# Performance work log

Measured on AMD Instinct MI355X. Metric: run time of the kernel, lower is better.

The kernel has to match this reference:

```python
"""One layer of a bidirectional hybrid encoder trunk with parallel head groups.

Inputs:
  x : (BATCH, SEQ, D_MODEL) float32 residual stream
  p : (DEPTH, BATCH, SEQ, PLE_DIM) float32 per-layer input embeddings
  plus per-layer parameters stacked on a leading DEPTH axis.
Output: (BATCH, SEQ, D_MODEL).

Per layer: h_n = RMSNorm(h); one combined input projection of h_n is split into
  [attention q | k | v | attention gate | SSM input u | SSM gate].
  Group A: 8-head / 2-kv-head grouped-query attention, per-head RMS-normalised
    q and k, 2-D axial rotary positions (row = t // GRID_W, col = t % GRID_W),
    bidirectional, evaluated in 128-query blocks; output * silu(gate_A).
  Group B: bidirectional S5-style complex-diagonal SSM, 64 channel groups of 16
    channels, each group driving a 64-dim complex state (MIMO), ZOH discretised,
    forward + backward associative scans summed, y = Re(C x) + D u, then
    GELU + GLU; output * silu(gate_B).
  Concatenate both groups -> single output projection -> residual add.
  Per-layer embedding: h += sigmoid(RMSNorm(h) W_g) * (p[i] W_p).
Final RMSNorm.
"""
import jax, jax.numpy as jnp
from jax import lax
import numpy as np

D_MODEL = 2048
BATCH = 2
SEQ = 4096
DEPTH = 1

GRID_W = 64
PLE_DIM = 256
D_ATTN = 1024
N_HEADS = 8
N_KV_HEADS = 2
HEAD_DIM = D_ATTN // N_HEADS
ROPE_THETA = 10000.0
Q_BLOCK = 128
D_SSM = 1024
SSM_GROUP = 16
N_SSM_GROUPS = D_SSM // SSM_GROUP
SSM_STATE = 64
DT_MIN = 0.001
DT_MAX = 0.1
D_MIX = D_ATTN + D_SSM
D_KV = N_KV_HEADS * HEAD_DIM
IN_SPLITS = (D_ATTN, D_KV, D_KV, D_ATTN, D_SSM, D_SSM)
D_IN = sum(IN_SPLITS)
EPS = 1e-6


def rms_norm(x, g):
    xf = x.astype(jnp.float32)
    y = xf * lax.rsqrt(jnp.mean(xf * xf, axis=-1, keepdims=True) + EPS)
    return (y * g.astype(jnp.float32)).astype(x.dtype)


def _rotate(x, ang):
    x1, x2 = jnp.split(x, 2, axis=-1)
    c = jnp.cos(ang)[None, :, None, :]
    s = jnp.sin(ang)[None, :, None, :]
    return jnp.concatenate([x1 * c - x2 * s, x2 * c + x1 * s], axis=-1)


def axial_rope(x, ang_row, ang_col):
    xf = x.astype(jnp.float32)
    half = x.shape[-1] // 2
    out = jnp.concatenate([_rotate(xf[..., :half], ang_row),
                           _rotate(xf[..., half:], ang_col)], axis=-1)
    return out.astype(x.dtype)


def grid_angles(L):
    rows_n = L // GRID_W
    rows = jnp.repeat(jnp.arange(rows_n), GRID_W).astype(jnp.float32)
    cols = jnp.tile(jnp.arange(GRID_W), rows_n).astype(jnp.float32)
    n_freq = HEAD_DIM // 4
    inv_freq = ROPE_THETA ** (-jnp.arange(n_freq, dtype=jnp.float32) / n_freq)
    return rows[:, None] * inv_freq[None, :], cols[:, None] * inv_freq[None, :]


def block_attention(q, k, v):
    bsz, L, H, Dh = q.shape
    kv = k.shape[2]
    rep = H // kv
    nb = L // Q_BLOCK
    scale = Dh ** -0.5
    qb = q.reshape(bsz, nb, Q_BLOCK, kv, rep, Dh).transpose(1, 0, 2, 3, 4, 5)

    def one_block(qblk):
        s = jnp.einsum('bqkrd,bskd->bkrqs', qblk, k).astype(jnp.float32) * scale
        pr = jax.nn.softmax(s, axis=-1).astype(v.dtype)
        return jnp.einsum('bkrqs,bskd->bqkrd', pr, v)

    o = lax.map(one_block, qb)
    return o.transpose(1, 0, 2, 3, 4, 5).reshape(bsz, L, H * Dh)


def _lin_combine(e1, e2):
    a1, b1 = e1
    a2, b2 = e2
    return a1 * a2, a2 * b1 + b2


def s5_bidirectional(u, a_re, a_im, log_dt, b_re, b_im, c_re, c_im, d):
    bsz, L, _ = u.shape
    ug = u.astype(jnp.float32).reshape(bsz, L, N_SSM_GROUPS, SSM_GROUP)
    uc = ug.astype(jnp.complex64)
    y = d.astype(jnp.float32).reshape(N_SSM_GROUPS, SSM_GROUP) * ug
    for direction in range(2):
        lam = lax.complex(jnp.minimum(a_re[direction].astype(jnp.float32), -1e-4),
                          a_im[direction].astype(jnp.float32))
        dt = jnp.exp(log_dt[direction].astype(jnp.float32))[:, None]
        lam_bar = jnp.exp(lam * dt)
        bmat = lax.complex(b_re[direction].astype(jnp.float32),
                           b_im[direction].astype(jnp.float32))
        b_bar = ((lam_bar - 1.0) / lam)[..., None] * bmat
        bu = jnp.einsum('blgh,gph->blgp', uc, b_bar)
        a = jnp.broadcast_to(lam_bar, bu.shape)
        _, xs = lax.associative_scan(_lin_combine, (a, bu), axis=1,
                                     reverse=(direction == 1))
        cmat = lax.complex(c_re[direction].astype(jnp.float32),
                           c_im[direction].astype(jnp.float32))
        y = y + jnp.real(jnp.einsum('blgp,ghp->blgh', xs, cmat))
    return y.reshape(bsz, L, D_SSM)


def setup_inputs(seed: int = 0) -> dict:
    key = jax.random.key(seed)
    ks = jax.random.split(key, 24)
    f32 = jnp.float32
    G, P, H = N_SSM_GROUPS, SSM_STATE, SSM_GROUP
    nrm = lambda k, shape, s: jax.random.normal(k, shape, f32) * s
    x = jax.random.normal(ks[0], (BATCH, SEQ, D_MODEL), f32)
    p = jax.random.normal(ks[1], (DEPTH, BATCH, SEQ, PLE_DIM), f32)
    norm_mix = 1.0 + nrm(ks[2], (DEPTH, D_MODEL), 0.02)
    w_in = nrm(ks[3], (DEPTH, D_MODEL, D_IN), D_MODEL ** -0.5)
    q_norm = 1.0 + nrm(ks[4], (DEPTH, HEAD_DIM), 0.02)
    k_norm = 1.0 + nrm(ks[5], (DEPTH, HEAD_DIM), 0.02)
    ssm_a_re = -0.5 + nrm(ks[6], (DEPTH, 2, G, P), 0.01)
    ssm_a_im = (np.pi * jnp.arange(P, dtype=f32))[None, None, None, :] + nrm(ks[7], (DEPTH, 2, G, P), 0.01)
    ssm_log_dt = jax.random.uniform(ks[8], (DEPTH, 2, G), f32,
                                    minval=float(np.log(DT_MIN)), maxval=float(np.log(DT_MAX)))
    ssm_b_re = nrm(ks[9], (DEPTH, 2, G, P, H), (0.5 / H) ** 0.5)
    ssm_b_im = nrm(ks[10], (DEPTH, 2, G, P, H), (0.5 / H) ** 0.5)
    ssm_c_re = nrm(ks[11], (DEPTH, 2, G, H, P), (0.5 / P) ** 0.5)
    ssm_c_im = nrm(ks[12], (DEPTH, 2, G, H, P), (0.5 / P) ** 0.5)
    ssm_d = nrm(ks[13], (DEPTH, D_SSM), 1.0)
    w_glu = nrm(ks[14], (DEPTH, D_SSM, 2 * D_SSM), D_SSM ** -0.5)
    b_glu = nrm(ks[15], (DEPTH, 2 * D_SSM), 0.01)
    w_out = nrm(ks[16], (DEPTH, D_MIX, D_MODEL), D_MIX ** -0.5)
    norm_ple = 1.0 + nrm(ks[17], (DEPTH, D_MODEL), 0.02)
    w_ple_gate = nrm(ks[18], (DEPTH, D_MODEL, D_MODEL), D_MODEL ** -0.5)
    w_ple_proj = nrm(ks[19], (DEPTH, PLE_DIM, D_MODEL), PLE_DIM ** -0.5)
    norm_final = 1.0 + nrm(ks[20], (D_MODEL,), 0.02)
    return {"x": x, "p": p, "norm_mix": norm_mix, "w_in": w_in,
            "q_norm": q_norm, "k_norm": k_norm,
            "ssm_a_re": ssm_a_re, "ssm_a_im": ssm_a_im, "ssm_log_dt": ssm_log_dt,
            "ssm_b_re": ssm_b_re, "ssm_b_im": ssm_b_im,
            "ssm_c_re": ssm_c_re, "ssm_c_im": ssm_c_im, "ssm_d": ssm_d,
            "w_glu": w_glu, "b_glu": b_glu, "w_out": w_out,
            "norm_ple": norm_ple, "w_ple_gate": w_ple_gate, "w_ple_proj": w_ple_proj,
            "norm_final": norm_final}


def reference(x, p, norm_mix, w_in, q_norm, k_norm, ssm_a_re, ssm_a_im, ssm_log_dt,
              ssm_b_re, ssm_b_im, ssm_c_re, ssm_c_im, ssm_d, w_glu, b_glu, w_out,
              norm_ple, w_ple_gate, w_ple_proj, norm_final):
    bsz, L, _ = x.shape
    ang_row, ang_col = grid_angles(L)
    split_idx = list(np.cumsum(IN_SPLITS)[:-1])
    h = x
    for i in range(DEPTH):
        hn = rms_norm(h, norm_mix[i])
        z = hn @ w_in[i]
        q, k, v, gate_a, u, gate_s = jnp.split(z, split_idx, axis=-1)

        q = q.reshape(bsz, L, N_HEADS, HEAD_DIM)
        k = k.reshape(bsz, L, N_KV_HEADS, HEAD_DIM)
        v = v.reshape(bsz, L, N_KV_HEADS, HEAD_DIM)
        q = axial_rope(rms_norm(q, q_norm[i]), ang_row, ang_col)
        k = axial_rope(rms_norm(k, k_norm[i]), ang_row, ang_col)
        y_attn = block_attention(q, k, v) * jax.nn.silu(gate_a)

        y_ssm = s5_bidirectional(u, ssm_a_re[i], ssm_a_im[i], ssm_log_dt[i],
                                 ssm_b_re[i], ssm_b_im[i], ssm_c_re[i], ssm_c_im[i],
                                 ssm_d[i])
        y_ssm = jax.nn.gelu(y_ssm).astype(x.dtype)
        glu = y_ssm @ w_glu[i] + b_glu[i]
        y_ssm = glu[..., :D_SSM] * jax.nn.sigmoid(glu[..., D_SSM:])
        y_ssm = y_ssm * jax.nn.silu(gate_s)

        h = h + jnp.concatenate([y_attn, y_ssm], axis=-1) @ w_out[i]

        gate = jax.nn.sigmoid(rms_norm(h, norm_ple[i]) @ w_ple_gate[i])
        h = h + gate * (p[i] @ w_ple_proj[i])
    return rms_norm(h, norm_final)
```

## Files before the change

kernel.hip:

```cpp
#include <hip/hip_runtime.h>
#include <hip/hip_cooperative_groups.h>
#include <cstdio>
#include <cstdint>
namespace cg = cooperative_groups;

#define LAS __attribute__((address_space(3)))
typedef unsigned short bf16_t;
typedef short bf16x8 __attribute__((ext_vector_type(8)));
typedef short s16x4 __attribute__((ext_vector_type(4)));
typedef float f32x4 __attribute__((ext_vector_type(4)));
typedef float f32x16 __attribute__((ext_vector_type(16)));
typedef unsigned u32x4 __attribute__((ext_vector_type(4)));
typedef unsigned u32x2 __attribute__((ext_vector_type(2)));

constexpr int T = 8192, SEQ = 4096, DM = 2048, DIN = 4608, DATT = 1024, DKV = 256, DSSM = 1024, PLE = 256;
constexpr int NG = 64, NCH = T / 16;
constexpr float EPS = 1e-6f;
#ifndef PH_MASK
#define PH_MASK 0xff
#endif
#ifndef GLDS_AUX
#define GLDS_AUX 0
#endif
#ifndef REP_MASK
// ... 470 lines not shown
namespace att {
constexpr int D = 128, NW = 8, QBLK = 32, KVBLK = 64;
constexpr float SCALE = 0.088388347648318440f;
constexpr float THR = 8.f;
constexpr int LDQ = DATT, LDK = DKV;
constexpr size_t SHM_V = KVBLK * D * 2, SHM_K = KVBLK * D * 2, SHM_ATTN = 2 * SHM_V + 2 * SHM_K + NW * 64 * 4;
#define KSWZ(row, colB) ((row) * 256 + ((colB) ^ (((row) & 7) << 4)))
#define SBAR() __builtin_amdgcn_sched_barrier(0)
__device__ __forceinline__ int crow(int r, int hi) { return (r & 3) + 8 * (r >> 2) + 4 * hi; }
__device__ __forceinline__ void partialSM(f32x16& p0, f32x16& p1, float& m_reg, float& mn, float& alpha) {
  constexpr float C = SCALE * 1.4426950408889634f;
  float pmax = p0[0]; for (int r = 1; r < 16; ++r) pmax = fmaxf(pmax, p0[r]); for (int r = 0; r < 16; ++r) pmax = fmaxf(pmax, p1[r]);
  { auto rr = __builtin_amdgcn_permlane32_swap(__float_as_uint(pmax), __float_as_uint(pmax), false, false);
    pmax = fmaxf(__uint_as_float(rr[0]), __uint_as_float(rr[1])); }
  if (__builtin_expect(__all(pmax - m_reg <= THR / SCALE), 1)) { mn = m_reg; alpha = 1.f; }
  else { mn = fmaxf(m_reg, pmax); alpha = __builtin_amdgcn_exp2f((m_reg - mn) * C); m_reg = mn; }
  float mnC = -mn * C;
  for (int r = 0; r < 16; ++r) p0[r] = fmaf(p0[r], C, mnC); for (int r = 0; r < 16; ++r) p1[r] = fmaf(p1[r], C, mnC);
  for (int r = 0; r < 16; ++r) p0[r] = __builtin_amdgcn_exp2f(p0[r]);
}
__device__ __forceinline__ void finishSM(f32x16& p0, f32x16& p1, float alpha, float& l_reg, bf16x8& pa0, bf16x8& pa1, bf16x8& pa2, bf16x8& pa3) {
  for (int r = 0; r < 16; ++r) p1[r] = __builtin_amdgcn_exp2f(p1[r]);
  float ps = 0; for (int r = 0; r < 16; ++r) ps += p0[r]; for (int r = 0; r < 16; ++r) ps += p1[r];
  { auto rr = __builtin_amdgcn_permlane32_swap(__float_as_uint(ps), __float_as_uint(ps), false, false);
    ps = __uint_as_float(rr[0]) + __uint_as_float(rr[1]); }
  l_reg = l_reg * alpha + ps;
#define PK4(P, BASE, OUT) do { unsigned a0 = cvt_pk_bf16(P[BASE + 0], P[BASE + 1]), a1 = cvt_pk_bf16(P[BASE + 2], P[BASE + 3]);   \
    unsigned b0 = cvt_pk_bf16(P[BASE + 4], P[BASE + 5]), b1 = cvt_pk_bf16(P[BASE + 6], P[BASE + 7]);                              \
    auto r0 = __builtin_amdgcn_permlane32_swap(a0, b0, false, false); auto r1 = __builtin_amdgcn_permlane32_swap(a1, b1, false, false); \
    u32x4 w = {r0[0], r1[0], r0[1], r1[1]}; OUT = *reinterpret_cast<bf16x8*>(&w); } while (0)
  PK4(p0, 0, pa0); PK4(p0, 8, pa1); PK4(p1, 0, pa2); PK4(p1, 8, pa3);
#undef PK4
}
__device__ __forceinline__ void qkt(f32x16& p0, f32x16& p1, const bf16_t* Ks, const bf16x8* qr, int r32, int hi) {
  p0 = f32x16{}; p1 = f32x16{};
  for (int d0 = 0; d0 < 8; ++d0) { int cb = (d0 * 16 + hi * 8) * 2;
    bf16x8 b0 = *reinterpret_cast<const bf16x8*>((const char*)Ks + KSWZ(r32, cb));
    bf16x8 b1 = *reinterpret_cast<const bf16x8*>((const char*)Ks + KSWZ(32 + r32, cb));
    p0 = __builtin_amdgcn_mfma_f32_32x32x16_bf16(b0, qr[d0], p0, 0, 0, 0);
    p1 = __builtin_amdgcn_mfma_f32_32x32x16_bf16(b1, qr[d0], p1, 0, 0, 0); }
}
__device__ __forceinline__ int v_st(int k, int c) { const int kk = (k & ~0xC) | ((k & 4) << 1) | ((k & 8) >> 1); return ((kk >> 3) * 4 + (c >> 5)) * 512 + ((kk & 7) * 32 + (c & 31)) * 2; }
__device__ __forceinline__ int v_rd_base(int lane) { return ((lane & 3) << 3) | (((lane >> 2) & 3) << 6) | (((lane >> 4) & 1) << 5) | (((lane >> 5) & 1) << 8); }
constexpr int v_rd_off(int d0, int ks, int half) { return d0 * 512 + ks * 4096 + half * 2048; }
template <int OFF> __device__ __forceinline__ s16x4 tr_read(int vb) {
  s16x4 r; asm volatile("ds_read_b64_tr_b16 %0, %1 offset:%2" : "=&v"(r) : "v"(vb), "i"(OFF) : "memory"); return r;
}
template <int D0> __device__ __forceinline__ void pv_one(f32x16& od, int vb, bf16x8 pa0, bf16x8 pa1, bf16x8 pa2, bf16x8 pa3) {
  const s16x4 l0 = tr_read<v_rd_off(D0, 0, 0)>(vb), h0 = tr_read<v_rd_off(D0, 0, 1)>(vb), l1 = tr_read<v_rd_off(D0, 1, 0)>(vb), h1 = tr_read<v_rd_off(D0, 1, 1)>(vb);
  const s16x4 l2 = tr_read<v_rd_off(D0, 2, 0)>(vb), h2 = tr_read<v_rd_off(D0, 2, 1)>(vb), l3 = tr_read<v_rd_off(D0, 3, 0)>(vb), h3 = tr_read<v_rd_off(D0, 3, 1)>(vb);
  asm volatile("s_waitcnt lgkmcnt(0)" ::: "memory"); SBAR();
#define PK(L, H) (bf16x8){L[0], L[1], L[2], L[3], H[0], H[1], H[2], H[3]}
  od = __builtin_amdgcn_mfma_f32_32x32x16_bf16(pa0, PK(l0, h0), od, 0, 0, 0);
  od = __builtin_amdgcn_mfma_f32_32x32x16_bf16(pa1, PK(l1, h1), od, 0, 0, 0);
  od = __builtin_amdgcn_mfma_f32_32x32x16_bf16(pa2, PK(l2, h2), od, 0, 0, 0);
  od = __builtin_amdgcn_mfma_f32_32x32x16_bf16(pa3, PK(l3, h3), od, 0, 0, 0);
#undef PK
}
__device__ __forceinline__ void pv_d0(f32x16* o, int vb, bf16x8 pa0, bf16x8 pa1, bf16x8 pa2, bf16x8 pa3) {
  pv_one<0>(o[0], vb, pa0, pa1, pa2, pa3); pv_one<1>(o[1], vb, pa0, pa1, pa2, pa3); pv_one<2>(o[2], vb, pa0, pa1, pa2, pa3); pv_one<3>(o[3], vb, pa0, pa1, pa2, pa3);
}
__device__ __forceinline__ void attn_dense_body(const bf16_t* __restrict__ Qb, const bf16_t* __restrict__ Kh, const bf16_t* __restrict__ Vh,
                                                const bf16_t* __restrict__ Gb, bf16_t* __restrict__ Yb, int seq, char* lds, const int wid) {
  const int lane = lane_id_opaque(), tid = wid * 64 + lane, r32 = lane & 31, hi = lane >> 5;
  bf16_t* V_lds = (bf16_t*)lds; bf16_t* K_lds = (bf16_t*)(lds + 2 * SHM_V);
  float* ws = (float*)(lds + 2 * SHM_V + 2 * SHM_K) + wid * 64; float* li_l = ws; float* al_l = ws + 32;
  float m_reg = -1e30f, l_reg = 0; f32x16 o[4] = {}; bf16x8 qr[8];
  const bf16_t* Qw = Qb + (long)(wid * QBLK + r32) * LDQ + hi * 8;
#pragma unroll
  for (int d0 = 0; d0 < 8; ++d0) qr[d0] = __builtin_nontemporal_load(reinterpret_cast<const bf16x8*>(Qw + d0 * 16));
  const int sr = tid >> 4, sc = (tid & 15) * 8, vst0 = v_st(sr, sc), vst1 = v_st(32 + sr, sc);
  const int vb0 = (int)(uintptr_t)V_lds + v_rd_base(lane);
  struct { bf16x8 vs0, vs1, ks0, ks1; } sr_[2];
#define SLOAD(i, k0) do { sr_[i].vs0 = *reinterpret_cast<const bf16x8*>(&Vh[(long)((k0) + sr) * LDK + sc]); sr_[i].vs1 = *reinterpret_cast<const bf16x8*>(&Vh[(long)((k0) + 32 + sr) * LDK + sc]); \
    sr_[i].ks0 = *reinterpret_cast<const bf16x8*>(&Kh[(long)((k0) + sr) * LDK + sc]); sr_[i].ks1 = *reinterpret_cast<const bf16x8*>(&Kh[(long)((k0) + 32 + sr) * LDK + sc]); } while (0)
#define SWRITE(b, i) do { *(bf16x8*)((char*)V_lds + (b) * SHM_V + vst0) = sr_[i].vs0;          \
    *(bf16x8*)((char*)V_lds + (b) * SHM_V + vst1) = sr_[i].vs1; int kc = sc * 2;               \
    *(bf16x8*)((char*)K_lds + (b) * SHM_K + KSWZ(sr, kc)) = sr_[i].ks0;                       \
    *(bf16x8*)((char*)K_lds + (b) * SHM_K + KSWZ(32 + sr, kc)) = sr_[i].ks1; } while (0)
#define SWAIT() asm volatile("s_waitcnt vmcnt(4)" ::: "memory")
#define RESC(a) do { if (__any((a) < 1.f)) { if (hi == 0) al_l[r32] = (a); asm volatile("s_waitcnt lgkmcnt(0)" ::: "memory"); \
    for (int d = 0; d < 4; ++d) for (int r = 0; r < 16; ++r) o[d][r] *= al_l[crow(r, hi)]; } } while (0)
  f32x16 pA0, pA1, pB0, pB1; float mnA, mnB, alA, alB; bf16x8 pa0, pa1, pa2, pa3; const int NT = seq / KVBLK;
  constexpr int SE = 0, SO = 1;
  SLOAD(SE, 0); asm volatile("s_waitcnt vmcnt(0)" ::: "memory"); SWRITE(0, SE); __syncthreads();
  qkt(pA0, pA1, K_lds, qr, r32, hi); partialSM(pA0, pA1, m_reg, mnA, alA);
  SLOAD(SO, KVBLK); if (2 < NT) SLOAD(SE, 2 * KVBLK);
  SWAIT(); SWRITE(1, SO); __syncthreads();
  for (int j = 1; j + 1 < NT; j += 2) {
    SBAR(); qkt(pB0, pB1, (bf16_t*)((char*)K_lds + SHM_K), qr, r32, hi);
    finishSM(pA0, pA1, alA, l_reg, pa0, pa1, pa2, pa3); SBAR();
    SLOAD(SO, (j + 2) * KVBLK); SBAR();
    pv_d0(o, vb0, pa0, pa1, pa2, pa3); partialSM(pB0, pB1, m_reg, mnB, alB);
    __syncthreads(); SWAIT(); SWRITE(0, SE);
    RESC(alB); __syncthreads();
    SBAR(); qkt(pA0, pA1, K_lds, qr, r32, hi);
    finishSM(pB0, pB1, alB, l_reg, pa0, pa1, pa2, pa3); SBAR();
    if (j + 3 < NT) SLOAD(SE, (j + 3) * KVBLK); SBAR();
    pv_d0(o, vb0 + (int)SHM_V, pa0, pa1, pa2, pa3); partialSM(pA0, pA1, m_reg, mnA, alA);
    __syncthreads(); SWAIT(); SWRITE(1, SO);
    RESC(alA); __syncthreads();
  }
  SBAR(); qkt(pB0, pB1, (bf16_t*)((char*)K_lds + SHM_K), qr, r32, hi);
  finishSM(pA0, pA1, alA, l_reg, pa0, pa1, pa2, pa3); SBAR();
  pv_d0(o, vb0, pa0, pa1, pa2, pa3); partialSM(pB0, pB1, m_reg, mnB, alB);
  __syncthreads(); RESC(alB);
  finishSM(pB0, pB1, alB, l_reg, pa0, pa1, pa2, pa3); SBAR();
  pv_d0(o, vb0 + (int)SHM_V, pa0, pa1, pa2, pa3);
  if (hi == 0) li_l[r32] = l_reg; asm volatile("s_waitcnt lgkmcnt(0)" ::: "memory");
  float rli[16];
#pragma unroll
  for (int r = 0; r < 16; ++r) rli[r] = __builtin_amdgcn_rcpf(li_l[crow(r, hi)]);
  bf16_t* Yw = Yb + (long)(wid * QBLK) * DM; const bf16_t* Gw = Gb + (long)(wid * QBLK) * DATT;
  __syncthreads();
  bf16_t* stg = (bf16_t*)(lds + wid * 8192);
#pragma unroll
  for (int r = 0; r < 16; ++r) { const int orow = crow(r, hi);
#pragma unroll
    for (int d0 = 0; d0 < 4; ++d0) stg[orow * 128 + d0 * 32 + r32] = (bf16_t)f2bf(o[d0][r] * rli[r]); }
  asm volatile("s_waitcnt lgkmcnt(0)" ::: "memory");
  const int l2 = lane_id_opaque();
#pragma unroll
  for (int i = 0; i < 8; ++i) { const int q = l2 + 64 * i, row = q >> 4, c8 = (q & 15) * 8;
    const u32x4 v = *(const u32x4*)(stg + row * 128 + c8); const u32x4 gg = __builtin_nontemporal_load((const u32x4*)(Gw + (unsigned)(row * DATT + c8)));
    u32x4 w; w.x = pk2(bflo(v.x) * bflo(gg.x), bfhi(v.x) * bfhi(gg.x)); w.y = pk2(bflo(v.y) * bflo(gg.y), bfhi(v.y) * bfhi(gg.y));
    w.z = pk2(bflo(v.z) * bflo(gg.z), bfhi(v.z) * bfhi(gg.z)); w.w = pk2(bflo(v.w) * bflo(gg.w), bfhi(v.w) * bfhi(gg.w));
    *(u32x4*)(Yw + (unsigned)(row * DM + c8)) = w; }
  __syncthreads();
#undef SLOAD
#undef SWRITE
#undef SWAIT
#undef RESC
}
#undef SBAR
}

__device__ __forceinline__ void p0_transpose_item(const float* W, int K, int N, bf16_t* WT, int wt_row0, const float* kscale, LAS float* scr, int k0, int n0, int lane) {
#pragma unroll
    for (int i = 0; i < 32; ++i) { const int kk = 2 * i + (lane >> 5); float v = W[(size_t)(k0 + kk) * N + n0 + (lane & 31)]; if (kscale) v *= kscale[k0 + kk]; scr[kk * 33 + (lane & 31)] = v; }
    LDS_WAIT(); asm volatile("" ::: "memory");
    const int c = lane & 7;
#pragma unroll
    for (int j = 0; j < 4; ++j) { const int n = (lane >> 3) + 8 * j; const LAS float* s = scr + (8 * c) * 33 + n;
        u32x4 o; o.x = pk2(s[0 * 33], s[1 * 33]); o.y = pk2(s[2 * 33], s[3 * 33]); o.z = pk2(s[4 * 33], s[5 * 33]); o.w = pk2(s[6 * 33], s[7 * 33]);
        *(u32x4*)(WT + (size_t)(wt_row0 + n) * K + k0 + 8 * c) = o; }
    LDS_WAIT(); asm volatile("" ::: "memory");
}

struct TrItem { const float* W; bf16_t* WT; const float* kscale; int K, N, wt_row0, k0, n0; };
__device__ __forceinline__ void p0_tr_load(const TrItem& d, float (&v)[32], int lane) {
#pragma unroll
    for (int i = 0; i < 32; ++i) { const int kk = 2 * i + (lane >> 5); v[i] = __builtin_nontemporal_load(d.W + (size_t)(d.k0 + kk) * d.N + d.n0 + (lane & 31)); }
    if (d.kscale) {
#pragma unroll
        for (int i = 0; i < 32; ++i) { const int kk = 2 * i + (lane >> 5); v[i] *= d.kscale[d.k0 + kk]; } }
}
__device__ __forceinline__ void p0_tr_store(const TrItem& d, const float (&v)[32], LAS float* scr, int lane) {
#pragma unroll
    for (int i = 0; i < 32; ++i) { const int kk = 2 * i + (lane >> 5); scr[kk * 33 + (lane & 31)] = v[i]; }
    LDS_WAIT(); asm volatile("" ::: "memory");
    const int c = lane & 7;
#pragma unroll
    for (int j = 0; j < 4; ++j) { const int n = (lane >> 3) + 8 * j; const LAS float* s = scr + (8 * c) * 33 + n;
        u32x4 o; o.x = pk2(s[0 * 33], s[1 * 33]); o.y = pk2(s[2 * 33], s[3 * 33]); o.z = pk2(s[4 * 33], s[5 * 33]); o.w = pk2(s[6 * 33], s[7 * 33]);
        *(u32x4*)(d.WT + (size_t)(d.wt_row0 + n) * d.K + d.k0 + 8 * c) = o; }
    LDS_WAIT(); asm volatile("" ::: "memory");
}
__device__ __forceinline__ void ssm_tables(const Args& a, int g, LAS unsigned char* lds, int tid) {
    LAS float* LD = (LAS float*)lds;
    LAS float* LBs = LD + 256;
    LAS float* BB = LBs + 256;
    LAS float* KT = BB + 4096;
    LAS float* CC = KT + 8192;
    float* lb16 = (float*)(a.ws + WS_LB16);
    bf16_t* WIN = (bf16_t*)(a.ws + WS_WIN) + (size_t)g * 256 * 256;
    bf16_t* WBIG = (bf16_t*)(a.ws + WS_WBIG) + (size_t)g * 256 * 512;
    for (int e = tid; e < 2048; e += 512) { const int d = e >> 10, r = e & 1023; const size_t ci_ = (size_t)(d * NG + g) * 1024 + r; CC[e * 2] = a.c_re[ci_]; CC[e * 2 + 1] = a.c_im[ci_]; }
    if (tid < 128) {
        const int d = tid >> 6, p = tid & 63; const int idx = (d * NG + g) * 64 + p;
        const float lr = fminf(a.a_re[idx], -1e-4f), li = a.a_im[idx];
        const float dt = expf(a.log_dt[d * NG + g]);
        const float er = expf(lr * dt); float sn, cs; sincosf(li * dt, &sn, &cs);
        const float br = er * cs, bi = er * sn;
        LD[tid * 2] = lr * dt; LD[tid * 2 + 1] = li * dt; LBs[tid * 2] = br; LBs[tid * 2 + 1] = bi;
        const float nr = br - 1.f, ni = bi, den = lr * lr + li * li;
        KT[tid * 2] = (nr * lr + ni * li) / den; KT[tid * 2 + 1] = (ni * lr - nr * li) / den;
        const float e16 = expf(16.f * lr * dt); float s16, c16; sincosf(16.f * li * dt, &s16, &c16);
        lb16[(g * 128 + tid) * 2] = e16 * c16; lb16[(g * 128 + tid) * 2 + 1] = e16 * s16;
    }
    __syncthreads();
    for (int e = tid; e < 2048; e += 512) {
        const int dp = e >> 4, h = e & 15, d = dp >> 6, p = dp & 63;
        const size_t bi_ = ((size_t)(d * NG + g) * 64 + p) * 16 + h;
        const float xr = a.b_re[bi_], xi = a.b_im[bi_], cr = KT[dp * 2], ci = KT[dp * 2 + 1];
        BB[e * 2] = cr * xr - ci * xi; BB[e * 2 + 1] = cr * xi + ci * xr;
    }
    __syncthreads();
    {
        const int d = tid >> 8, hp = (tid >> 4) & 15, h = tid & 15; float acc[16];
#pragma unroll
        for (int t = 0; t < 16; ++t) acc[t] = 0.f;
        const LAS float* cc = CC + ((d * 16 + hp) * 64) * 2;
        for (int p = 0; p < 64; ++p) {
            const float c_r = cc[p * 2], c_i = cc[p * 2 + 1], b_r = BB[((d * 64 + p) * 16 + h) * 2], b_i = BB[((d * 64 + p) * 16 + h) * 2 + 1];
            float wr = c_r * b_r - c_i * b_i, wi = c_r * b_i + c_i * b_r; const float l_r = LBs[(d * 64 + p) * 2], l_i = LBs[(d * 64 + p) * 2 + 1];
#pragma unroll
            for (int t = 0; t < 16; ++t) { acc[t] += wr; const float nr = wr * l_r - wi * l_i; wi = wr * l_i + wi * l_r; wr = nr; }
        }
#pragma unroll
        for (int t = 0; t < 16; ++t) KT[((d * 16 + t) * 16 + hp) * 16 + h] = acc[t];
    }
    __syncthreads();
    for (int q = tid; q < 8192; q += 512) {
        const int n = q >> 5, kc = q & 31, s = kc >> 1, h0 = (kc & 1) * 8, j = n >> 4, hp = n & 15;
        float v[8];
#pragma unroll
        for (int e = 0; e < 8; ++e) { const int h = h0 + e;
            if (s < j) v[e] = KT[((0 * 16 + (j - s)) * 16 + hp) * 16 + h];
            else if (s > j) v[e] = KT[((1 * 16 + (s - j)) * 16 + hp) * 16 + h];
            else v[e] = KT[((0 * 16 + 0) * 16 + hp) * 16 + h] + KT[((1 * 16 + 0) * 16 + hp) * 16 + h] + (h == hp ? a.ssm_d[g * 16 + h] : 0.f); }
        u32x4 w; w.x = pk2(v[0], v[1]); w.y = pk2(v[2], v[3]); w.z = pk2(v[4], v[5]); w.w = pk2(v[6], v[7]);
        *(u32x4*)(WBIG + (size_t)n * 512 + s * 16 + h0) = w;
    }
    for (int q = tid; q < 2048; q += 512) {
        const int p = q & 63, js = (q >> 6) & 15, d = q >> 10; const float ldr = LD[(d * 64 + p) * 2], ldi = LD[(d * 64 + p) * 2 + 1];
        {   const float pw = (float)(d == 0 ? js + 1 : 16 - js); const float er = expf(pw * ldr); float sn, cs; sincosf(pw * ldi, &sn, &cs); const float pr = er * cs, pi = er * sn;
#pragma unroll
            for (int hp = 0; hp < 16; ++hp) { const float c_r = CC[((d * 16 + hp) * 64 + p) * 2], c_i = CC[((d * 16 + hp) * 64 + p) * 2 + 1];
                *(unsigned*)(WBIG + (size_t)(js * 16 + hp) * 512 + 256 + d * 128 + 2 * p) = pk2(c_r * pr - c_i * pi, -(c_r * pi + c_i * pr)); } }
        {   const float pw = (float)(d == 0 ? 15 - js : js); const float er = expf(pw * ldr); float sn, cs; sincosf(pw * ldi, &sn, &cs); const float pr = er * cs, pi = er * sn;
            float zr[16], zi[16];
#pragma unroll
            for (int h = 0; h < 16; ++h) { const float b_r = BB[((d * 64 + p) * 16 + h) * 2], b_i = BB[((d * 64 + p) * 16 + h) * 2 + 1]; zr[h] = pr * b_r - pi * b_i; zi[h] = pr * b_i + pi * b_r; }
            bf16_t* d0 = WIN + (size_t)(d * 128 + p) * 256 + js * 16; bf16_t* d1 = d0 + (size_t)64 * 256;
            u32x4 w; w.x = pk2(zr[0], zr[1]); w.y = pk2(zr[2], zr[3]); w.z = pk2(zr[4], zr[5]); w.w = pk2(zr[6], zr[7]); *(u32x4*)d0 = w;
            w.x = pk2(zr[8], zr[9]); w.y = pk2(zr[10], zr[11]); w.z = pk2(zr[12], zr[13]); w.w = pk2(zr[14], zr[15]); *(u32x4*)(d0 + 8) = w;
            w.x = pk2(zi[0], zi[1]); w.y = pk2(zi[2], zi[3]); w.z = pk2(zi[4], zi[5]); w.w = pk2(zi[6], zi[7]); *(u32x4*)d1 = w;
            w.x = pk2(zi[8], zi[9]); w.y = pk2(zi[10], zi[11]); w.z = pk2(zi[12], zi[13]); w.w = pk2(zi[14], zi[15]); *(u32x4*)(d1 + 8) = w; }
    }
    __syncthreads();
}

#define XB_TMO      128
#define XB_XCNT(j)  (256  + 64 * (j))
#define XB_XSUB(j)  (1280 + 64 * (j))
#define XB_XGEN(j)  (2304 + 64 * (j))
#define XB_TOP      3328
#define XB_TOPGEN   3392
#define XCD_BAR_WORDS 3456
#define XB_SPIN_CAP (1u << 18)
__device__ __forceinline__ unsigned xb_ld(unsigned* p)              { return __hip_atomic_load(p, __ATOMIC_RELAXED, __HIP_MEMORY_SCOPE_AGENT); }
__device__ __forceinline__ unsigned xb_add(unsigned* p, unsigned v) { return __hip_atomic_fetch_add(p, v, __ATOMIC_RELAXED, __HIP_MEMORY_SCOPE_AGENT); }
__device__ __forceinline__ unsigned xb_xcc_id() { return (unsigned)__builtin_amdgcn_s_getreg((3 << 11) | 20) & 0xFu; }
#define XB_SPIN(cond, bar) do { unsigned _sp = 0; while (cond) { __builtin_amdgcn_s_sleep(1); \
    if ((++_sp & 255u) == 0u) { if (xb_ld(&(bar)[XB_TMO])) break; if (_sp > XB_SPIN_CAP) { atomicAdd(&(bar)[XB_TMO], 1u); break; } } } } while (0)
struct XcdBarrier { unsigned* bar; unsigned x; volatile LAS unsigned* st; };
__device__ __forceinline__ XcdBarrier xcd_barrier_post(unsigned* bar, volatile LAS unsigned* st, bool leader) {
    XcdBarrier b; b.bar = bar; b.x = xb_xcc_id(); b.st = st;
    if (leader) (void)xb_add(&bar[XB_XCNT(b.x)], 1u);
    return b;
}
__device__ __forceinline__ void xcd_barrier_complete(unsigned* bar, unsigned x, unsigned& nloc, unsigned& nx) {
    const unsigned G = gridDim.x * gridDim.y * gridDim.z;
    unsigned sum, cnt, mine, sp = 0u;
    for (;;) {
        sum = 0u; cnt = 0u; mine = 0u;
#pragma unroll
        for (unsigned j = 0; j < 16; ++j) { const unsigned c = xb_ld(&bar[XB_XCNT(j)]); sum += c; cnt += (c > 0u) ? 1u : 0u; mine = (j == x) ? c : mine; }
        if (sum == G) break;
        __builtin_amdgcn_s_sleep(1);
        if ((++sp & 255u) == 0u) { if (xb_ld(&bar[XB_TMO])) break; if (sp > XB_SPIN_CAP) { atomicAdd(&bar[XB_TMO], 1u); break; } }
    }
    nloc = mine > 0u ? mine : 1u; nx = cnt > 0u ? cnt : 1u;
}
__device__ __forceinline__ void xcd_barrier(const XcdBarrier& b, bool leader) {
    asm volatile("s_waitcnt vmcnt(0)" ::: "memory");
    __syncthreads();
    if (leader) {
        unsigned* bar = b.bar;
        __builtin_amdgcn_s_waitcnt(0);
        unsigned nloc = b.st[0], nx = b.st[1];
        if (nloc == 0u) { xcd_barrier_complete(bar, b.x, nloc, nx); b.st[0] = nloc; b.st[1] = nx; }
        const unsigned old = xb_add(&bar[XB_XSUB(b.x)], 1u);
        const unsigned gen = old / nloc;
        if (old + 1u == (gen + 1u) * nloc) {
            __builtin_amdgcn_fence(__ATOMIC_RELEASE, "agent");
            asm volatile("s_waitcnt vmcnt(0)" ::: "memory");
            const unsigned og = xb_add(&bar[XB_TOP], 1u);
            const unsigned tg = og / nx;
            if (og + 1u == (tg + 1u) * nx) xb_add(&bar[XB_TOPGEN], 1u);
            else XB_SPIN(xb_ld(&bar[XB_TOPGEN]) == tg, bar);
            __builtin_amdgcn_fence(__ATOMIC_ACQUIRE, "agent");
            xb_add(&bar[XB_XGEN(b.x)], 1u);
            asm volatile("s_waitcnt vmcnt(0)" ::: "memory");
        } else {
            XB_SPIN(xb_ld(&bar[XB_XGEN(b.x)]) == gen, bar);
            __builtin_amdgcn_fence(__ATOMIC_ACQUIRE, "agent");
            asm volatile("s_waitcnt vmcnt(0)" ::: "memory");
        }
    }
    __syncthreads();
}

__global__ void __launch_bounds__(512, 2) fwd_kernel(Args a) {
    extern __shared__ __attribute__((aligned(16))) unsigned char lds_raw[];
    LAS unsigned char* lds = (LAS unsigned char*)lds_raw;
    cg::grid_group grid = cg::this_grid();
    const int wave = __builtin_amdgcn_readfirstlane(threadIdx.x >> 6);
    const bool leader = (wave == 0) && (lane_id_opaque() == 0);
    volatile LAS unsigned* xst = (volatile LAS unsigned*)(lds + XBST_OFF);
    if (leader) { xst[0] = 0u; xst[1] = 0u; }
    __syncthreads();
    if (a.ws == nullptr) grid.sync();
    const XcdBarrier xbar = xcd_barrier_post((unsigned*)(a.ws + WS_BAR), xst, leader);
#define GRID_SYNC() xcd_barrier(xbar, (wave == 0) && (lane_id_opaque() == 0))
#define LANE_IDS const int lane = lane_id_opaque(), tid = wave * 64 + lane; (void)tid;
    const int G = gridDim.x, bid = blockIdx.x;
    unsigned char* ws = a.ws;
    bf16_t* W1T = (bf16_t*)(ws + WS_W1T); bf16_t* WGLUT = (bf16_t*)(ws + WS_WGLUT); bf16_t* WOT = (bf16_t*)(ws + WS_WOT); bf16_t* WGT = (bf16_t*)(ws + WS_WGT); bf16_t* WPT = (bf16_t*)(ws + WS_WPT);
    float2* ROPE = (float2*)(ws + WS_ROPE); float* RINV = (float*)(ws + WS_RINV); float* LB16 = (float*)(ws + WS_LB16); float* SSQ1 = (float*)(ws + WS_SSQ1); float* SSQ2 = (float*)(ws + WS_SSQ2);
    bf16_t* PB = (bf16_t*)(ws + WS_PB); bf16_t* WIN = (bf16_t*)(ws + WS_WIN); bf16_t* WBIG = (bf16_t*)(ws + WS_WBIG);
    bf16_t* XB = (bf16_t*)(ws + WS_XB); bf16_t* HB = (bf16_t*)(ws + WS_XB);
    bf16_t* Q = (bf16_t*)(ws + WS_Q); bf16_t* KB = (bf16_t*)(ws + WS_K); bf16_t* VB = (bf16_t*)(ws + WS_V); bf16_t* GA = (bf16_t*)(ws + WS_GA); bf16_t* GS = (bf16_t*)(ws + WS_GS);
    bf16_t* UCAT = (bf16_t*)(ws + WS_UCAT); bf16_t* PPB = (bf16_t*)(ws + WS_UCAT); bf16_t* YMIX = (bf16_t*)(ws + WS_YMIX); bf16_t* YS = (bf16_t*)(ws + WS_YS);

#pragma unroll
    for (int rep_ = 0; rep_ < 1 + ((REP_MASK >> 0) & 1); ++rep_) { LANE_IDS
        const int gw = bid * 8 + wave, NGW = G * 8;
        LAS float* scr = (LAS float*)(lds + wave * 16384);
        constexpr int I1 = 32 * 144, I2 = 16 * 64, I3 = 32 * 64, I4 = 32 * 64, I5 = 4 * 64, NIT = I1 + I2 + I3 + I4 + I5;
        auto item_desc = [&](int r) -> TrItem {
            if (r < I1) { const int kb = r / 144, lgg = r % 144, pn = lgg >> 3, lg = lgg & 7, wtg = pn * 8 + 4 * (lg & 1) + 2 * (lg >> 2) + ((lg >> 1) & 1);
                return TrItem{a.w_in, W1T, a.norm_mix, DM, DIN, wtg * 32, kb * 64, lgg * 32}; } r -= I1;
            if (r < I2) { const int kb = r / 64, lgg = r % 64, l2 = lgg & 31, wtg = (l2 >> 2) * 8 + 4 * (lgg >> 5) + (l2 & 3);
                return TrItem{a.w_glu, WGLUT, nullptr, DSSM, 2 * DSSM, wtg * 32, kb * 64, lgg * 32}; } r -= I2;
            if (r < I3) { const int kb = r / 64, lgg = r % 64; return TrItem{a.w_out, WOT, nullptr, DM, DM, lgg * 32, kb * 64, lgg * 32}; } r -= I3;
            if (r < I4) { const int kb = r / 64, lgg = r % 64; return TrItem{a.w_ple_gate, WGT, a.norm_ple, DM, DM, lgg * 32, kb * 64, lgg * 32}; } r -= I4;
            const int kb = r / 64, lgg = r % 64; return TrItem{a.w_ple_proj, WPT, nullptr, PLE, DM, lgg * 32, kb * 64, lgg * 32};
        };
#pragma unroll
        for (int rq_ = 0; rq_ < 1 + ((REP_MASK >> 8) & 1); ++rq_)
        for (int it = gw; it < NIT; it += 2 * NGW) {
            const bool two = it + NGW < NIT;
            const TrItem dA = item_desc(it), dB = item_desc(two ? it + NGW : it);
            float vA[32], vB[32];
            p0_tr_load(dA, vA, lane); if (two) p0_tr_load(dB, vB, lane);
            p0_tr_store(dA, vA, scr, lane); if (two) p0_tr_store(dB, vB, scr, lane);
        }
#pragma unroll
        for (int rq_ = 0; rq_ < 1 + ((REP_MASK >> 9) & 1); ++rq_)
        for (int m = gw; m < T; m += 2 * NGW) {
            const int m2 = m + NGW; const bool two = m2 < T;
            const f32x4* xr = (const f32x4*)(a.x + (size_t)m * DM) + lane; const f32x4* xr2 = (const f32x4*)(a.x + (size_t)(two ? m2 : m) * DM) + lane;
            f32x4 v[8], w2[8]; float s = 0.f, s2 = 0.f;
#pragma unroll
            for (int j = 0; j < 8; ++j) v[j] = __builtin_nontemporal_load(xr + 64 * j);
#pragma unroll
            for (int j = 0; j < 8; ++j) w2[j] = __builtin_nontemporal_load(xr2 + 64 * j);
#pragma unroll
            for (int j = 0; j < 8; ++j) { s += (v[j][0] * v[j][0] + v[j][1] * v[j][1]) + (v[j][2] * v[j][2] + v[j][3] * v[j][3]); s2 += (w2[j][0] * w2[j][0] + w2[j][1] * w2[j][1]) + (w2[j][2] * w2[j][2] + w2[j][3] * w2[j][3]); }
            s = wave_sum(s); s2 = wave_sum(s2);
            if (lane == 0) { RINV[m] = rsqrtf(s * (1.f / DM) + EPS); if (two) RINV[m2] = rsqrtf(s2 * (1.f / DM) + EPS); }
            u32x2* o = (u32x2*)(XB + (size_t)m * DM) + lane; u32x2* o2 = (u32x2*)(XB + (size_t)m2 * DM) + lane;
#pragma unroll
            for (int j = 0; j < 8; ++j) { u32x2 w; w.x = pk2(v[j][0], v[j][1]); w.y = pk2(v[j][2], v[j][3]); o[64 * j] = w; }
            if (two) {
#pragma unroll
                for (int j = 0; j < 8; ++j) { u32x2 w; w.x = pk2(w2[j][0], w2[j][1]); w.y = pk2(w2[j][2], w2[j][3]); o2[64 * j] = w; } }
        }
        for (int i = bid * 512 + tid; i < T * PLE / 4; i += G * 512) { const f32x4 v = __builtin_nontemporal_load((const f32x4*)a.p + i); u32x2 w; w.x = pk2(v[0], v[1]); w.y = pk2(v[2], v[3]); ((u32x2*)PB)[i] = w; }
        for (int i = bid * 512 + tid; i < 2048; i += G * 512) { const int pos = i >> 5, f = i & 31; const float inv = powf(10000.f, -(float)f / 32.f); float sn, cs; sincosf((float)pos * inv, &sn, &cs); ROPE[i] = make_float2(cs, sn); }
    GRID_SYNC(); }


    if constexpr ((REP_MASK >> 10) & 1) { GRID_SYNC(); GRID_SYNC(); GRID_SYNC(); GRID_SYNC(); }
#pragma unroll
    for (int rep_ = 0; rep_ < 1 + ((REP_MASK >> 1) & 1); ++rep_) { LANE_IDS
        { pg8::Gemm g{XB, W1T, DM, DM, DM, 0, 0}; pg8::StaticOrder S; S.init(T, 14 * 256, G, bid);
          pg8::Epi1 E{RINV, a.q_norm, a.k_norm, ROPE, Q, KB, VB, GA, GS, UCAT, (LAS float*)(lds + XCH_OFF), 0};
          pg8::gemm_phase<pg8::Epi1, pg8::StaticOrder, true>(lds, g, S, E, wave); }
        __syncthreads();
        for (int gi = bid - (G - NG); gi >= 0 && gi < NG; gi += NG) ssm_tables(a, gi, lds, tid);
    GRID_SYNC(); }

#pragma unroll
    for (int rep_ = 0; rep_ < 1 + ((REP_MASK >> 2) & 1); ++rep_) {
#pragma unroll
        for (int rq_ = 0; rq_ < 2; ++rq_) {
        if (bid < 2 * NG) { if (rq_ == 1 && !((REP_MASK >> 6) & 1)) break;
            pg8::BatchOrder S{2 * NG, G, bid};
            { pg8::Gemm g{UCAT, WIN, 256, 512, 256, (size_t)NCH * 512 * 2, (size_t)256 * 256 * 2};
              pg8::EpiS1 E{LB16, UCAT}; pg8::gemm_phase<pg8::EpiS1, pg8::BatchOrder, true>(lds, g, S, E, wave); }
            asm volatile("s_waitcnt vmcnt(0)\n\tbuffer_inv sc1\n\ts_waitcnt vmcnt(0)" ::: "memory"); __syncthreads();
            { pg8::Gemm g{UCAT, WBIG, 512, 512, 512, (size_t)NCH * 512 * 2, (size_t)256 * 512 * 2};
              pg8::EpiS2 E{YS}; pg8::gemm_phase<pg8::EpiS2, pg8::BatchOrder, true>(lds, g, S, E, wave); }
        } else { if (rq_ == 1 && !((REP_MASK >> 11) & 1)) break;
            pg8::Gemm g{XB, W1T + (size_t)14 * 256 * DM, DM, DM, DM, 0, 0}; pg8::ListOrder S{bid - 2 * NG, 128, G};
            pg8::Epi1 E{RINV, a.q_norm, a.k_norm, ROPE, Q, KB, VB, GA, GS, UCAT, (LAS float*)(lds + XCH_OFF), 14};
            pg8::gemm_phase<pg8::Epi1, pg8::ListOrder, true>(lds, g, S, E, wave);
        }
        __syncthreads(); }
#pragma unroll
        for (int rq_ = 0; rq_ < 1 + ((REP_MASK >> 7) & 1); ++rq_)
        for (int un = bid; un < 256; un += G) {
            const int x = un & 7, jj = un >> 3, b = x >> 2, kvh = (x >> 1) & 1, idx = (x & 1) * 32 + jj, h = kvh * 4 + (idx >> 4), qb = idx & 15;
            const size_t tok0 = (size_t)b * SEQ + qb * 256;
            att::attn_dense_body(Q + tok0 * DATT + h * 128, KB + (size_t)b * SEQ * DKV + kvh * 128, VB + (size_t)b * SEQ * DKV + kvh * 128,
                                 GA + tok0 * DATT + h * 128, YMIX + tok0 * DM + h * 128, SEQ, (char*)lds_raw, wave);
        }
    GRID_SYNC(); }

#pragma unroll
    for (int rep_ = 0; rep_ < 1 + ((REP_MASK >> 3) & 1); ++rep_) {
        { pg8::StaticOrder S; S.init(T, 2 * DSSM, G, bid); pg8::Unit ua, ub;
          if (S.next(0, ua)) { ub = ua;
            pg8::Gemm ga{YS, WGLUT, DSSM, DSSM, DSSM, 0, 0}; pg8::EpiGlu Ea{a.b_glu, GS, YMIX};
            pg8::Gemm gb{PB, WPT, PLE, PLE, PLE, 0, 0}; pg8::EpiBf Eb{PPB, DM};
            pg8::gemm_phase2<pg8::EpiGlu, pg8::EpiBf>(lds, ga, ua, Ea, gb, ub, Eb, wave); } }
    GRID_SYNC(); }

#pragma unroll
    for (int rep_ = 0; rep_ < 1 + ((REP_MASK >> 4) & 1); ++rep_) {
        pg8::Gemm g{YMIX, WOT, DM, DM, DM, 0, 0}; pg8::StaticOrder S; S.init(T, DM, G, bid);
        pg8::EpiOut E{a.x, a.out, HB, SSQ1}; pg8::gemm_phase<pg8::EpiOut, pg8::StaticOrder, true>(lds, g, S, E, wave);
    GRID_SYNC(); }


    { LANE_IDS
        pg8::StaticOrder S; S.init(T, DM, G, bid); pg8::Unit u0;
        LAS float* r2 = (LAS float*)(lds + R2_OFF);
        if (S.next(0, u0) && tid < 256) { const float* sp = SSQ1 + (size_t)(u0.pm * 256 + tid) * 32; float s = 0.f;
#pragma unroll
            for (int i = 0; i < 8; ++i) { const f32x4 v = ((const f32x4*)sp)[i]; s += (v[0] + v[1]) + (v[2] + v[3]); }
            r2[tid] = rsqrtf(s * (1.f / DM) + EPS); }
        __syncthreads();
        pg8::Gemm g{HB, WGT, DM, DM, DM, 0, 0};
        pg8::EpiGate E{a.out, PPB, SSQ2, (unsigned*)ws, a.norm_final, r2, HB}; pg8::gemm_phase<pg8::EpiGate, pg8::StaticOrder, true>(lds, g, S, E, wave);
    }
}

extern "C" void kernel_launch(void* const* d_in, const int* in_sizes, int n_in, void* d_out, int out_size, void* d_ws, size_t ws_size, hipStream_t stream) {
    static int grid = 0;
    if (grid == 0) {
        if (n_in != 21 || in_sizes[0] != T * DM || out_size != T * DM || ws_size < WS_END) { fprintf(stderr, "kernel_launch: unexpected shapes (n_in %d, in0 %d, out %d, ws %zu)\n", n_in, n_in > 0 ? in_sizes[0] : -1, out_size, ws_size); grid = -1; return; }
        int dev = 0, cus = 0, per_cu = 0;
        hipGetDevice(&dev); hipDeviceGetAttribute(&cus, hipDeviceAttributeMultiprocessorCount, dev);
        if (hipFuncSetAttribute((const void*)fwd_kernel, hipFuncAttributeMaxDynamicSharedMemorySize, LDS_BYTES) != hipSuccess) { fprintf(stderr, "kernel_launch: hipFuncSetAttribute failed\n"); grid = -1; return; }
        hipOccupancyMaxActiveBlocksPerMultiprocessor(&per_cu, (const void*)fwd_kernel, 512, LDS_BYTES);
        (void)hipGetLastError();
        if (per_cu < 1) fprintf(stderr, "kernel_launch: occupancy query reports %d blocks per CU\n", per_cu);
        grid = cus > 256 ? 256 : cus;
    }
    if (grid < 0) return;
    Args a{};
    const float** f = (const float**)&a;
    for (int i = 0; i < 21; ++i) f[i] = (const float*)d_in[i];
    a.out = (float*)d_out; a.ws = (unsigned char*)d_ws;
    if (hipMemsetAsync(d_ws, 0, WS_CTL_BYTES, stream) != hipSuccess) { fprintf(stderr, "kernel_launch: hipMemsetAsync failed\n"); return; }
    void* args[] = {&a};
    hipError_t e = hipLaunchCooperativeKernel((const void*)fwd_kernel, dim3(grid), dim3(512), args, LDS_BYTES, stream);
    if (e != hipSuccess) fprintf(stderr, "kernel_launch: cooperative launch failed: %s (grid %d)\n", hipGetErrorString(e), grid);
}
```

Before: 594.8 us.

## Split phase-0 grid barrier into arrive/wait to overlap weight transposes

Splits the grid barrier after the prologue into an arrive half and a wait half. The work the first GEMM phase needs (W_in transpose, x cast and norm, p cast, rope table) runs before the arrive. The remaining weight transposes (GLU, out, PLE gate, PLE proj) run between arrive and wait, so blocks that finish early do useful work instead of idling at the barrier. The transposes still complete before the wait, so correctness holds as long as the arrive/wait state bookkeeping in LDS slots 5 and 6 is correct.

```diff
diff --git a/kernel.hip b/kernel.hip
--- a/kernel.hip
+++ b/kernel.hip
@@ -796,6 +796,43 @@
     __syncthreads();
 }
 
+__device__ __forceinline__ void xcd_barrier_arrive(const XcdBarrier& b, bool leader) {
+    asm volatile("s_waitcnt vmcnt(0)" ::: "memory");
+    __syncthreads();
+    if (leader) {
+        unsigned* bar = b.bar;
+        __builtin_amdgcn_s_waitcnt(0);
+        unsigned nloc = b.st[0], nx = b.st[1];
+        if (nloc == 0u) { xcd_barrier_complete(bar, b.x, nloc, nx); b.st[0] = nloc; b.st[1] = nx; }
+        const unsigned old = xb_add(&bar[XB_XSUB(b.x)], 1u);
+        const unsigned gen = old / nloc;
+        if (old + 1u == (gen + 1u) * nloc) {
+            __builtin_amdgcn_fence(__ATOMIC_RELEASE, "agent");
+            asm volatile("s_waitcnt vmcnt(0)" ::: "memory");
+            const unsigned og = xb_add(&bar[XB_TOP], 1u);
+            const unsigned tg = og / nx;
+            if (og + 1u == (tg + 1u) * nx) { xb_add(&bar[XB_TOPGEN], 1u); b.st[5] = 3u; } else b.st[5] = 2u;
+            b.st[6] = tg;
+        } else { b.st[5] = 1u; b.st[6] = gen; }
+    }
+}
+__device__ __forceinline__ void xcd_barrier_wait(const XcdBarrier& b, bool leader) {
+    if (leader) {
+        unsigned* bar = b.bar; const unsigned role = b.st[5], g = b.st[6];
+        if (role >= 2u) {
+            if (role == 2u) XB_SPIN(xb_ld(&bar[XB_TOPGEN]) == g, bar);
+            __builtin_amdgcn_fence(__ATOMIC_ACQUIRE, "agent");
+            xb_add(&bar[XB_XGEN(b.x)], 1u);
+            asm volatile("s_waitcnt vmcnt(0)" ::: "memory");
+        } else {
+            XB_SPIN(xb_ld(&bar[XB_XGEN(b.x)]) == g, bar);
+            __builtin_amdgcn_fence(__ATOMIC_ACQUIRE, "agent");
+            asm volatile("s_waitcnt vmcnt(0)" ::: "memory");
+        }
+    }
+    __syncthreads();
+}
+
 __global__ void __launch_bounds__(512, 2) fwd_kernel(Args a) {
     extern __shared__ __attribute__((aligned(16))) unsigned char lds_raw[];
     LAS unsigned char* lds = (LAS unsigned char*)lds_raw;
@@ -834,37 +871,45 @@
         };
 #pragma unroll
         for (int rq_ = 0; rq_ < 1 + ((REP_MASK >> 8) & 1); ++rq_)
-        for (int it = gw; it < NIT; it += 2 * NGW) {
+        for (int it = gw; it < I1; it += 2 * NGW) {
+            const bool two = it + NGW < I1;
+            const TrItem dA = item_desc(it), dB = item_desc(two ? it + NGW : it);
+            float vA[32], vB[32];
+            p0_tr_load(dA, vA, lane); if (two) p0_tr_load(dB, vB, lane);
+            p0_tr_store(dA, vA, scr, lane); if (two) p0_tr_store(dB, vB, scr, lane);
+        }
+#pragma unroll
+        for (int rq_ = 0; rq_ < 1 + ((REP_MASK >> 9) & 1); ++rq_)
+        for (int m = gw; m < T; m += 2 * NGW) {
+            const int m2 = m + NGW; const bool two = m2 < T;
+            const f32x4* xr = (const f32x4*)(a.x + (size_t)m * DM) + lane; const f32x4* xr2 = (const f32x4*)(a.x + (size_t)(two ? m2 : m) * DM) + lane;
+            f32x4 v[8], w2[8]; float s = 0.f, s2 = 0.f;
+#pragma unroll
+            for (int j = 0; j < 8; ++j) v[j] = __builtin_nontemporal_load(xr + 64 * j);
+#pragma unroll
+            for (int j = 0; j < 8; ++j) w2[j] = __builtin_nontemporal_load(xr2 + 64 * j);
+#pragma unroll
+            for (int j = 0; j < 8; ++j) { s += (v[j][0] * v[j][0] + v[j][1] * v[j][1]) + (v[j][2] * v[j][2] + v[j][3] * v[j][3]); s2 += (w2[j][0] * w2[j][0] + w2[j][1] * w2[j][1]) + (w2[j][2] * w2[j][2] + w2[j][3] * w2[j][3]); }
+            s = wave_sum(s); s2 = wave_sum(s2);
+            if (lane == 0) { RINV[m] = rsqrtf(s * (1.f / DM) + EPS); if (two) RINV[m2] = rsqrtf(s2 * (1.f / DM) + EPS); }
+            u32x2* o = (u32x2*)(XB + (size_t)m * DM) + lane; u32x2* o2 = (u32x2*)(XB + (size_t)m2 * DM) + lane;
+#pragma unroll
+            for (int j = 0; j < 8; ++j) { u32x2 w; w.x = pk2(v[j][0], v[j][1]); w.y = pk2(v[j][2], v[j][3]); o[64 * j] = w; }
+            if (two) {
+#pragma unroll
+                for (int j = 0; j < 8; ++j) { u32x2 w; w.x = pk2(w2[j][0], w2[j][1]); w.y = pk2(w2[j][2], w2[j][3]); o2[64 * j] = w; } }
+        }
+        for (int i = bid * 512 + tid; i < T * PLE / 4; i += G * 512) { const f32x4 v = __builtin_nontemporal_load((const f32x4*)a.p + i); u32x2 w; w.x = pk2(v[0], v[1]); w.y = pk2(v[2], v[3]); ((u32x2*)PB)[i] = w; }
+        for (int i = bid * 512 + tid; i < 2048; i += G * 512) { const int pos = i >> 5, f = i & 31; const float inv = powf(10000.f, -(float)f / 32.f); float sn, cs; sincosf((float)pos * inv, &sn, &cs); ROPE[i] = make_float2(cs, sn); }
+        xcd_barrier_arrive(xbar, (wave == 0) && (lane_id_opaque() == 0));
+        for (int it = I1 + gw; it < NIT; it += 2 * NGW) {
             const bool two = it + NGW < NIT;
             const TrItem dA = item_desc(it), dB = item_desc(two ? it + NGW : it);
             float vA[32], vB[32];
             p0_tr_load(dA, vA, lane); if (two) p0_tr_load(dB, vB, lane);
             p0_tr_store(dA, vA, scr, lane); if (two) p0_tr_store(dB, vB, scr, lane);
         }
-#pragma unroll
-        for (int rq_ = 0; rq_ < 1 + ((REP_MASK >> 9) & 1); ++rq_)
-        for (int m = gw; m < T; m += 2 * NGW) {
-            const int m2 = m + NGW; const bool two = m2 < T;
-            const f32x4* xr = (const f32x4*)(a.x + (size_t)m * DM) + lane; const f32x4* xr2 = (const f32x4*)(a.x + (size_t)(two ? m2 : m) * DM) + lane;
-            f32x4 v[8], w2[8]; float s = 0.f, s2 = 0.f;
-#pragma unroll
-            for (int j = 0; j < 8; ++j) v[j] = __builtin_nontemporal_load(xr + 64 * j);
-#pragma unroll
-            for (int j = 0; j < 8; ++j) w2[j] = __builtin_nontemporal_load(xr2 + 64 * j);
-#pragma unroll
-            for (int j = 0; j < 8; ++j) { s += (v[j][0] * v[j][0] + v[j][1] * v[j][1]) + (v[j][2] * v[j][2] + v[j][3] * v[j][3]); s2 += (w2[j][0] * w2[j][0] + w2[j][1] * w2[j][1]) + (w2[j][2] * w2[j][2] + w2[j][3] * w2[j][3]); }
-            s = wave_sum(s); s2 = wave_sum(s2);
-            if (lane == 0) { RINV[m] = rsqrtf(s * (1.f / DM) + EPS); if (two) RINV[m2] = rsqrtf(s2 * (1.f / DM) + EPS); }
-            u32x2* o = (u32x2*)(XB + (size_t)m * DM) + lane; u32x2* o2 = (u32x2*)(XB + (size_t)m2 * DM) + lane;
-#pragma unroll
-            for (int j = 0; j < 8; ++j) { u32x2 w; w.x = pk2(v[j][0], v[j][1]); w.y = pk2(v[j][2], v[j][3]); o[64 * j] = w; }
-            if (two) {
-#pragma unroll
-                for (int j = 0; j < 8; ++j) { u32x2 w; w.x = pk2(w2[j][0], w2[j][1]); w.y = pk2(w2[j][2], w2[j][3]); o2[64 * j] = w; } }
-        }
-        for (int i = bid * 512 + tid; i < T * PLE / 4; i += G * 512) { const f32x4 v = __builtin_nontemporal_load((const f32x4*)a.p + i); u32x2 w; w.x = pk2(v[0], v[1]); w.y = pk2(v[2], v[3]); ((u32x2*)PB)[i] = w; }
-        for (int i = bid * 512 + tid; i < 2048; i += G * 512) { const int pos = i >> 5, f = i & 31; const float inv = powf(10000.f, -(float)f / 32.f); float sn, cs; sincosf((float)pos * inv, &sn, &cs); ROPE[i] = make_float2(cs, sn); }
-    GRID_SYNC(); }
+        xcd_barrier_wait(xbar, (wave == 0) && (lane_id_opaque() == 0)); }
 
 
     if constexpr ((REP_MASK >> 10) & 1) { GRID_SYNC(); GRID_SYNC(); GRID_SYNC(); GRID_SYNC(); }
```

After: 593.9 us. About the same (-0.2%).
